# Performance work log

Measured on AMD Instinct MI355X. Metric: run time of the kernel, lower is better.

The kernel has to match this reference:

```python
import math
import jax, jax.numpy as jnp
from jax import lax
import numpy as np

D_MODEL = 2048
BATCH = 4
SEQ = 4096
DEPTH = 2

CTX_LEN = 256
GRID_W = 64
NORM_EPS = 1e-6

HY_WIDTH = D_MODEL
HY_EMB = 33
HY_BANDS = (HY_EMB - 1) // 2
HY_FILTER_HIDDEN = 64
HY_FAST_DECAY_PCT = 0.3
HY_SLOW_DECAY_PCT = 1.5
HY_DECAY_TARGET = 1e-2

RET_HEADS = 8
RET_QK_DIM = D_MODEL // RET_HEADS
RET_V_DIM = 2 * D_MODEL // RET_HEADS
RET_QK_WIDTH = RET_HEADS * RET_QK_DIM
RET_V_WIDTH = RET_HEADS * RET_V_DIM
RET_CHUNK = 128
ROPE_BASE = 10000.0

SPLIT_SIZES = (RET_QK_WIDTH, RET_QK_WIDTH, RET_V_WIDTH, RET_V_WIDTH, 3 * HY_WIDTH, HY_WIDTH, 2 * D_MODEL)
IN_WIDTH = sum(SPLIT_SIZES)
ADA_WIDTH = 3 * D_MODEL


def rmsnorm(x, g):
    xf = x.astype(jnp.float32)
    y = xf * lax.rsqrt(jnp.mean(xf * xf, axis=-1, keepdims=True) + NORM_EPS)
    return (y * g.astype(jnp.float32)).astype(x.dtype)


def ada_modulation(cond, ada_w, ada_b):
    mod = jax.nn.silu(cond) @ ada_w + ada_b
    return jnp.split(mod, 3, axis=-1)


def short_conv(u, w, b):
    L = u.shape[1]
    up = jnp.pad(u, ((0, 0), (1, 1), (0, 0)))
    return up[:, 0:L] * w[0] + up[:, 1:L + 1] * w[1] + up[:, 2:L + 2] * w[2] + b


def hyena_filters(L, w1, b1, w2, b2, w3, b3, freq, w_out):
    t = jnp.linspace(0.0, 1.0, L, dtype=jnp.float32)[:, None]
    ang = 2.0 * math.pi * jnp.arange(L, dtype=jnp.float32)[:, None] / L
    f = jnp.linspace(1e-4, HY_BANDS - 1, HY_BANDS, dtype=jnp.float32)[None, :]
    z = jnp.concatenate([t, jnp.cos(f * ang), -jnp.sin(f * ang)], axis=-1).astype(w1.dtype)
    h = jnp.sin(freq * (z @ w1 + b1))
    h = jnp.sin(freq * (h @ w2 + b2))
    h = jnp.sin(freq * (h @ w3 + b3))
    h = (h @ w_out).astype(jnp.float32)
    max_decay = math.log(HY_DECAY_TARGET) / HY_FAST_DECAY_PCT
    min_decay = math.log(HY_DECAY_TARGET) / HY_SLOW_DECAY_PCT
    deltas = jnp.abs(jnp.linspace(min_decay, max_decay, HY_WIDTH, dtype=jnp.float32))
    window = jnp.exp(-t * deltas[None, :])
    return h[:, :HY_WIDTH] * window, h[:, HY_WIDTH:] * window


def fft_long_conv(u, hf, hb):
    L, C = hf.shape
    k = jnp.concatenate([hf, jnp.zeros((1, C), jnp.float32), hb[1:][::-1]], axis=0)
    kf = jnp.fft.rfft(k, n=2 * L, axis=0)
    uf = jnp.fft.rfft(u.astype(jnp.float32), n=2 * L, axis=1)
    y = jnp.fft.irfft(uf * kf[None], n=2 * L, axis=1)[:, :L]
    return y.astype(u.dtype)


def to_heads(u, d):
    B, L, _ = u.shape
    return u.reshape(B, L, RET_HEADS, d).transpose(0, 2, 1, 3).astype(jnp.float32)


def rotary_2d(u, row, col):
    dh = u.shape[-1]
    half, quarter = dh // 2, dh // 4
    inv = 1.0 / (ROPE_BASE ** (jnp.arange(quarter, dtype=jnp.float32) / quarter))

    def rot(part, pos):
        a = pos[:, None] * inv[None, :]
        cos, sin = jnp.cos(a), jnp.sin(a)
        p1, p2 = part[..., :quarter], part[..., quarter:]
        return jnp.concatenate([p1 * cos - p2 * sin, p1 * sin + p2 * cos], axis=-1)

    return jnp.concatenate([rot(u[..., :half], row), rot(u[..., half:], col)], axis=-1)


def retention_scan(q, k, v, log_gamma, s0):
    B, H, L, _ = q.shape
    dv = v.shape[-1]
    n = L // RET_CHUNK

    def chunks(u):
        return u.reshape(B, H, n, RET_CHUNK, u.shape[-1]).transpose(2, 0, 1, 3, 4)

    idx = jnp.arange(RET_CHUNK, dtype=jnp.float32)
    lg = log_gamma.astype(jnp.float32)[:, None]
    diff = idx[:, None] - idx[None, :]
    inner_decay = jnp.where(diff >= 0, jnp.exp(lg[:, :, None] * jnp.maximum(diff, 0.0)), 0.0)
    q_decay = jnp.exp(lg * (idx + 1.0))[:, :, None]
    k_decay = jnp.exp(lg * (RET_CHUNK - 1.0 - idx))[:, :, None]
    chunk_decay = jnp.exp(lg * RET_CHUNK)[:, :, None]

    def step(s, blk):
        qi, ki, vi = blk
        scores = jnp.einsum('bhqd,bhkd->bhqk', qi, ki) * inner_decay
        o = jnp.einsum('bhqk,bhkv->bhqv', scores, vi) + jnp.einsum('bhqd,bhdv->bhqv', qi * q_decay, s)
        s = s * chunk_decay + jnp.einsum('bhkd,bhkv->bhdv', ki * k_decay, vi)
        return s, o

    s, o = lax.scan(step, s0, (chunks(q), chunks(k), chunks(v)))
    return o.transpose(1, 2, 0, 3, 4).reshape(B, H, L, dv), s


def head_rmsnorm(o):
    return o * lax.rsqrt(jnp.mean(o * o, axis=-1, keepdims=True) + NORM_EPS)


def mixer(h, rope_pos, s0_f, s0_b, w_in, conv_w, conv_b, f_w1, f_b1, f_w2, f_b2, f_w3, f_b3,
          f_freq, f_wout, hy_bias, log_decay, w_hy_out, w_ret_out, w_o):
    B, L, _ = h.shape
    points = np.cumsum(SPLIT_SIZES)[:-1].tolist()
    q, k, v, ret_gate, hy_in, hy_gate, merge_gate = jnp.split(h @ w_in, points, axis=-1)

    hf, hb = hyena_filters(L, f_w1, f_b1, f_w2, f_b2, f_w3, f_b3, f_freq, f_wout)
    hv, hx0, hx1 = jnp.split(short_conv(hy_in, conv_w, conv_b), 3, axis=-1)
    hv = hv * hx1
    hv = fft_long_conv(hv, hf, hb) + hy_bias * hv
    hy_y = hv * hx0

    q = to_heads(q, RET_QK_DIM)
    k = to_heads(k, RET_QK_DIM) * (RET_QK_DIM ** -0.5)
    v = to_heads(v, RET_V_DIM)
    if rope_pos is not None:
        q = rotary_2d(q, rope_pos[0], rope_pos[1])
        k = rotary_2d(k, rope_pos[0], rope_pos[1])
    o_f, s_f = retention_scan(q, k, v, log_decay[0], s0_f)
    o_b, s_b = retention_scan(jnp.flip(q, 2), jnp.flip(k, 2), jnp.flip(v, 2), log_decay[1], s0_b)
    o = head_rmsnorm(o_f + jnp.flip(o_b, 2))
    ret_y = o.transpose(0, 2, 1, 3).reshape(B, L, RET_V_WIDTH).astype(h.dtype)

    g_hy, g_ret = jnp.split(merge_gate, 2, axis=-1)
    hy_out = (hy_y * jax.nn.silu(hy_gate)) @ w_hy_out
    ret_out = (ret_y * jax.nn.silu(ret_gate)) @ w_ret_out
    out = (jax.nn.sigmoid(g_hy) * hy_out + jax.nn.sigmoid(g_ret) * ret_out) @ w_o
    return out, s_f, s_b


def context_states(h_ctx, w_in, log_decay):
    kv = h_ctx @ w_in[:, RET_QK_WIDTH:2 * RET_QK_WIDTH + RET_V_WIDTH]
    k, v = jnp.split(kv, [RET_QK_WIDTH], axis=-1)
    k = to_heads(k, RET_QK_DIM) * (RET_QK_DIM ** -0.5)
    v = to_heads(v, RET_V_DIM)
    L = k.shape[2]
    pos = jnp.arange(L, dtype=jnp.float32)
    w_f = jnp.exp(log_decay[0][:, None] * (L - 1.0 - pos))
    w_b = jnp.exp(log_decay[1][:, None] * pos)
    s_f = jnp.einsum('bhld,hl,bhlv->bhdv', k, w_f, v)
    s_b = jnp.einsum('bhld,hl,bhlv->bhdv', k, w_b, v)
    return s_f, s_b


def setup_inputs(seed: int = 0) -> dict:
    key = jax.random.key(seed)
    ks = jax.random.split(key, 24)
    f32 = jnp.float32

    def nrm(k, shape, s):
        return jax.random.normal(k, shape, f32) * s

    base_decay = np.log(-np.log(1.0 - 2.0 ** (-5.0 - np.arange(RET_HEADS)))).astype(np.float32)
    return {
        "x": nrm(ks[0], (BATCH, SEQ, D_MODEL), 1.0),
        "c": nrm(ks[1], (BATCH, D_MODEL), 1.0),
        "ctx": nrm(ks[2], (BATCH, CTX_LEN, D_MODEL), 1.0),
        "c_ctx": nrm(ks[3], (D_MODEL,), 1.0),
        "ln_g": 1.0 + nrm(ks[4], (DEPTH, D_MODEL), 0.02),
        "ada_w": nrm(ks[5], (DEPTH, D_MODEL, ADA_WIDTH), 0.5 * D_MODEL ** -0.5),
        "ada_b": nrm(ks[6], (DEPTH, ADA_WIDTH), 0.02),
        "w_in": nrm(ks[7], (DEPTH, D_MODEL, IN_WIDTH), D_MODEL ** -0.5),
        "hy_conv_w": nrm(ks[8], (DEPTH, 3, 3 * HY_WIDTH), 3.0 ** -0.5),
        "hy_conv_b": nrm(ks[9], (DEPTH, 3 * HY_WIDTH), 0.02),
        "hy_filt_w1": nrm(ks[10], (DEPTH, HY_EMB, HY_FILTER_HIDDEN), HY_EMB ** -0.5),
        "hy_filt_b1": nrm(ks[11], (DEPTH, HY_FILTER_HIDDEN), 0.02),
        "hy_filt_w2": nrm(ks[12], (DEPTH, HY_FILTER_HIDDEN, HY_FILTER_HIDDEN), HY_FILTER_HIDDEN ** -0.5),
        "hy_filt_b2": nrm(ks[13], (DEPTH, HY_FILTER_HIDDEN), 0.02),
        "hy_filt_w3": nrm(ks[14], (DEPTH, HY_FILTER_HIDDEN, HY_FILTER_HIDDEN), HY_FILTER_HIDDEN ** -0.5),
        "hy_filt_b3": nrm(ks[15], (DEPTH, HY_FILTER_HIDDEN), 0.02),
        "hy_filt_freq": 1.0 + nrm(ks[16], (DEPTH, HY_FILTER_HIDDEN), 0.02),
        "hy_filt_wout": nrm(ks[17], (DEPTH, HY_FILTER_HIDDEN, 2 * HY_WIDTH), 0.2 * HY_FILTER_HIDDEN ** -0.5),
        "hy_bias": nrm(ks[18], (DEPTH, HY_WIDTH), 0.1),
        "ret_decay": jnp.asarray(base_decay)[None, None, :] + nrm(ks[19], (DEPTH, 2, RET_HEADS), 0.01),
        "w_hy_out": nrm(ks[20], (DEPTH, HY_WIDTH, D_MODEL), HY_WIDTH ** -0.5),
        "w_ret_out": nrm(ks[21], (DEPTH, RET_V_WIDTH, D_MODEL), RET_V_WIDTH ** -0.5),
        "w_o": nrm(ks[22], (DEPTH, D_MODEL, D_MODEL), D_MODEL ** -0.5),
        "final_g": 1.0 + nrm(ks[23], (D_MODEL,), 0.02),
    }


def reference(x, c, ctx, c_ctx, ln_g, ada_w, ada_b, w_in, hy_conv_w, hy_conv_b, hy_filt_w1,
              hy_filt_b1, hy_filt_w2, hy_filt_b2, hy_filt_w3, hy_filt_b3, hy_filt_freq,
              hy_filt_wout, hy_bias, ret_decay, w_hy_out, w_ret_out, w_o, final_g):
    B, L, _ = x.shape
    rows = L // GRID_W
    row = jnp.repeat(jnp.arange(rows, dtype=jnp.float32), GRID_W)
    col = jnp.tile(jnp.arange(GRID_W, dtype=jnp.float32), rows)
    zero_state = jnp.zeros((B, RET_HEADS, RET_QK_DIM, RET_V_DIM), jnp.float32)

    for i in range(DEPTH):
        log_decay = -jnp.exp(ret_decay[i].astype(jnp.float32))
        mixer_params = (w_in[i], hy_conv_w[i], hy_conv_b[i], hy_filt_w1[i], hy_filt_b1[i],
                        hy_filt_w2[i], hy_filt_b2[i], hy_filt_w3[i], hy_filt_b3[i],
                        hy_filt_freq[i], hy_filt_wout[i], hy_bias[i], log_decay,
                        w_hy_out[i], w_ret_out[i], w_o[i])

        sh_c, sc_c, g_c = ada_modulation(c_ctx[None, None, :], ada_w[i], ada_b[i])
        h_ctx = rmsnorm(ctx, ln_g[i]) * (1.0 + sc_c) + sh_c
        if i < DEPTH - 1:
            out_c, s_ctx_f, s_ctx_b = mixer(h_ctx, None, zero_state, zero_state, *mixer_params)
            ctx_next = ctx + g_c * out_c
        else:
            s_ctx_f, s_ctx_b = context_states(h_ctx, w_in[i], log_decay)
            ctx_next = ctx

        sh, sc, g = ada_modulation(c[:, None, :], ada_w[i], ada_b[i])
        h = rmsnorm(x, ln_g[i]) * (1.0 + sc) + sh
        out, _, _ = mixer(h, (row, col), s_ctx_f, s_ctx_b, *mixer_params)
        x = x + g * out
        ctx = ctx_next

    return rmsnorm(x, final_g)
```

## Files before the change

### kernel.hip

```cpp
#include <hip/hip_runtime.h>
#include <hip/hip_cooperative_groups.h>
#include <cstdio>
namespace cg = cooperative_groups;
#ifndef PROBE
#define PROBE 0
#endif

typedef unsigned short bf16_t;
typedef short bf16x8 __attribute__((ext_vector_type(8)));
typedef float f32x4 __attribute__((ext_vector_type(4)));
typedef float f32x16 __attribute__((ext_vector_type(16)));
typedef unsigned u32x4 __attribute__((ext_vector_type(4)));
typedef unsigned u32x2 __attribute__((ext_vector_type(2)));
typedef short s16x4 __attribute__((ext_vector_type(4)));
#define DI __device__ __forceinline__

DI int otid(int wid) { int t; asm volatile("v_mbcnt_lo_u32_b32 %0, -1, 0\n\tv_mbcnt_hi_u32_b32 %0, -1, %0" : "=v"(t)); return wid * 64 + t; }
DI float wsum(float v, int lane) {
#pragma unroll
  for (int o = 32; o > 0; o >>= 1) v += __int_as_float(__builtin_amdgcn_ds_bpermute((lane ^ o) << 2, __float_as_int(v)));
  return v; }
DI float bf2f(bf16_t u) { return __uint_as_float(((unsigned)u) << 16); }
typedef __bf16 bf16v2 __attribute__((ext_vector_type(2)));
typedef float f32v2 __attribute__((ext_vector_type(2)));
DI unsigned pk2(float lo, float hi) { f32v2 v = {lo, hi}; bf16v2 b = __builtin_convertvector(v, bf16v2); return __builtin_bit_cast(unsigned, b); }
DI bf16_t f2bf(float f) { return (bf16_t)(pk2(f, 0.f) & 0xffffu); }
DI float lo2f(unsigned u) { return __uint_as_float(u << 16); }
DI float hi2f(unsigned u) { return __uint_as_float(u & 0xffff0000u); }
DI float sigmoidf_(float v) { return 1.f / (1.f + __expf(-v)); }
DI float siluf_(float v) { return v / (1.f + __expf(-v)); }

constexpr int DM = 2048, NB = 4, SEQ = 4096, CTXL = 256, NLAT = NB * SEQ, NCTX = NB * CTXL, MT = NLAT + NCTX;
constexpr int INW = 24576, NH = 8, DK = 256, DV = 512, TT = SEQ + CTXL;
constexpr int LOFF = 4128, GLEN = 8320;      constexpr size_t G_LAYER = ((size_t)2048 * 8320 * 2 + 255) & ~(size_t)255;
constexpr int USTR = 6560;

constexpr size_t AL(size_t x) { return (x + 255) & ~(size_t)255; }
constexpr size_t OFF_WTIN = 0;
constexpr size_t OFF_WTHY = OFF_WTIN + AL((size_t)INW * DM * 2);
constexpr size_t OFF_WTRET = OFF_WTHY + AL((size_t)DM * DM * 2);
constexpr size_t OFF_WTO = OFF_WTRET + AL((size_t)DM * 4096 * 2);
constexpr size_t OFF_G = OFF_WTO + AL((size_t)DM * DM * 2);
constexpr size_t OFF_GC = OFF_G + 2 * AL((size_t)DM * GLEN * 2);
constexpr size_t OFF_MOD = OFF_GC + AL((size_t)DM * 512 * 4);
constexpr size_t OFF_H = OFF_MOD + AL((size_t)2 * 5 * 6144 * 4);
constexpr size_t OFF_PQ = OFF_H + AL((size_t)MT * DM * 2);
constexpr size_t OFF_PK = OFF_PQ + AL((size_t)MT * DM * 2);
constexpr size_t OFF_PV = OFF_PK + AL((size_t)MT * DM * 2);
constexpr size_t OFF_PRG = OFF_PV + AL((size_t)MT * 4096 * 2);
constexpr size_t OFF_PHY = OFF_PRG + AL((size_t)MT * 4096 * 2);
constexpr size_t OFF_PHG = OFF_PHY + AL((size_t)MT * 6144 * 2);
constexpr size_t OFF_PMG = OFF_PHG + AL((size_t)MT * DM * 2);
constexpr size_t OFF_KT = OFF_PMG + AL((size_t)MT * 4096 * 2);
constexpr size_t OFF_VT = OFF_KT + AL((size_t)NB * NH * DK * TT * 2);
constexpr size_t OFF_UT = OFF_VT + AL((size_t)NB * NH * DV * TT * 2);
constexpr size_t OFF_UTC = OFF_UT + AL((size_t)DM * NB * SEQ * 2);
constexpr size_t OFF_HV = OFF_UTC + AL((size_t)DM * NB * CTXL * 2);
constexpr size_t OFF_HX0 = OFF_HV + AL((size_t)MT * DM * 2);
constexpr size_t OFF_CTXR = OFF_HX0 + AL((size_t)MT * DM * 2);
constexpr size_t OFF_BAR = OFF_CTXR + AL((size_t)NCTX * DM * 4);
constexpr size_t WS_NEED = OFF_BAR + AL((size_t)3456 * 4);
constexpr size_t OFF_OF = OFF_KT, OFF_OB = OFF_PHY, OFF_T1 = OFF_PHY + AL((size_t)MT * 4096 * 2);

struct Params {
  const float *x, *c, *ctx, *c_ctx, *ln_g, *ada_w, *ada_b, *w_in, *conv_w, *conv_b, *fw1, *fb1, *fw2, *fb2, *fw3, *fb3, *ffreq, *fwout, *hy_bias, *ret_decay, *w_hy_out, *w_ret_out, *w_o, *final_g;
  float* out;
  unsigned char* ws;
  int wid, pad_;
};


#define XB_TMO      128
#define XB_XCNT(j)  (256  + 64 * (j))
#define XB_XSUB(j)  (1280 + 64 * (j))
#define XB_XGEN(j)  (2304 + 64 * (j))
#define XB_TOP      3328
#define XB_TOPGEN   3392
#define XCD_BAR_WORDS 3456
#define XB_SPIN_CAP (1u << 18)
#define XLAS __attribute__((address_space(3)))
DI unsigned xb_ld(unsigned* p)              { return __hip_atomic_load(p, __ATOMIC_RELAXED, __HIP_MEMORY_SCOPE_AGENT); }
DI unsigned xb_add(unsigned* p, unsigned v) { return __hip_atomic_fetch_add(p, v, __ATOMIC_RELAXED, __HIP_MEMORY_SCOPE_AGENT); }
DI unsigned xb_xcc_id() { return (unsigned)__builtin_amdgcn_s_getreg((3 << 11) | 20) & 0xFu; }
#define XB_SPIN(cond, bar) do { unsigned _sp = 0; while (cond) { __builtin_amdgcn_s_sleep(1); \
    if ((++_sp & 255u) == 0u) { if (xb_ld(&(bar)[XB_TMO])) break; if (_sp > XB_SPIN_CAP) { atomicAdd(&(bar)[XB_TMO], 1u); break; } } } } while (0)
struct XcdBarrier { unsigned* bar; unsigned x; volatile XLAS unsigned* st; };
DI XcdBarrier xcd_barrier_post(unsigned* bar, volatile XLAS unsigned* st, bool leader) {
    XcdBarrier b; b.bar = bar; b.x = xb_xcc_id(); b.st = st;
    if (leader) (void)xb_add(&bar[XB_XCNT(b.x)], 1u);
    return b;
}
DI void xcd_barrier_complete(unsigned* bar, unsigned x, unsigned& nloc, unsigned& nx) {
    const unsigned G = gridDim.x * gridDim.y * gridDim.z;
    unsigned sum, cnt, mine, sp = 0u;
    for (;;) {
        sum = 0u; cnt = 0u; mine = 0u;
#pragma unroll
        for (unsigned j = 0; j < 16; ++j) { const unsigned c = xb_ld(&bar[XB_XCNT(j)]); sum += c; cnt += (c > 0u) ? 1u : 0u; mine = (j == x) ? c : mine; }
        if (sum == G) break;
        __builtin_amdgcn_s_sleep(1);
        if ((++sp & 255u) == 0u) { if (xb_ld(&bar[XB_TMO])) break; if (sp > XB_SPIN_CAP) { atomicAdd(&bar[XB_TMO], 1u); break; } }
    }
    nloc = mine > 0u ? mine : 1u; nx = cnt > 0u ? cnt : 1u;
}
DI void xcd_barrier(const XcdBarrier& b, bool leader) {
    asm volatile("s_waitcnt vmcnt(0)" ::: "memory");
    __syncthreads();
    if (leader) {
        unsigned* bar = b.bar;
        __builtin_amdgcn_s_waitcnt(0);
        unsigned nloc = b.st[0], nx = b.st[1];
        if (nloc == 0u) { xcd_barrier_complete(bar, b.x, nloc, nx); b.st[0] = nloc; b.st[1] = nx; }
        const unsigned old = xb_add(&bar[XB_XSUB(b.x)], 1u);
        const unsigned gen = old / nloc;
// ... 101 lines not shown
            PG8_LDB(B0, 1, 0); PG8_SCHED; PG8_LDA(At, 1, 0); PG8_STAGE(PG8_SA(0, 1), a2 + hstep, voffA);
            PG8_WAIT_L(8); PG8_BAR; PG8_WAIT_L(0); PG8_MMA(0, 0, At, B0); PG8_BAR; PG8_SCHED;
            PG8_LDB(B1, 1, 1); PG8_STAGE(PG8_SB(1, 0), b3, voffB);
            PG8_BAR; PG8_WAIT_L(0); PG8_MMA(0, 1, At, B1); PG8_BAR;
            PG8_LDA(At, 1, 1); PG8_STAGE(PG8_SA(1, 0), a3, voffA);
            PG8_BAR; PG8_WAIT_L(0); PG8_MMA(1, 0, At, B0); PG8_BAR; PG8_SCHED;
            PG8_STAGE(PG8_SB(1, 1), b3 + hstep, voffB);
            PG8_WAIT_V(6); PG8_BAR; PG8_MMA(1, 1, At, B1); PG8_BAR;
        }
        if constexpr (!Epi::AFTER_DRAIN) { E(acc, cur, wr, wc, fr, fq); S.done(cur); }
        if (!has_next) break;
#pragma unroll
        for (int a = 0; a < 2; ++a)
#pragma unroll
            for (int b = 0; b < 2; ++b)
#pragma unroll
                for (int m = 0; m < 4; ++m)
#pragma unroll
                    for (int n = 0; n < 2; ++n) acc[a][b][m][n] = (f32x4){0.f, 0.f, 0.f, 0.f};
        cur = nxt; cA = nA; cB = nB; ++ui;
    }
    PG8_WAIT_V(0);
    if (wr == 0) PG8_BAR;
    PG8_BAR;
    if constexpr (Epi::AFTER_DRAIN) { E.fused(acc, cur, wr, wc, fr, fq, lds, wid, lane); S.done(cur); }
#undef PG8_SA
#undef PG8_SB
#undef PG8_STAGE
#undef PG8_LDA
#undef PG8_LDB
#undef PG8_MMA

#undef PG8_WAIT_V
#undef PG8_WAIT_L
#undef PG8_BAR
#undef PG8_SCHED
}
}

struct EpiG1 {
  static constexpr bool PERM = true, AFTER_DRAIN = false;
  unsigned char* ws;
  DI void operator()(const f32x4 (&acc)[2][2][4][2], const pg8::Unit& u, int wr, int wc, int fr, int fq) const {
    const int pn = u.pn; size_t off; int ld, c0;
    if (pn < 8) { off = OFF_PQ; ld = 2048; c0 = pn * 256; }
    else if (pn < 16) { off = OFF_PK; ld = 2048; c0 = (pn - 8) * 256; }
    else if (pn < 32) { off = OFF_PV; ld = 4096; c0 = (pn - 16) * 256; }
    else if (pn < 48) { off = OFF_PRG; ld = 4096; c0 = (pn - 32) * 256; }
    else if (pn < 72) { off = OFF_PHY; ld = 6144; c0 = (pn - 48) * 256; }
    else if (pn < 80) { off = OFF_PHG; ld = 2048; c0 = (pn - 72) * 256; }
    else { off = OFF_PMG; ld = 4096; c0 = (pn - 80) * 256; }
    bf16_t* base = (bf16_t*)(ws + off);
    const int row0 = u.pm * 256 + wr * 64 + fr, col0 = c0 + wc * 32 + 8 * fq;
#pragma unroll
    for (int ai = 0; ai < 2; ++ai)
#pragma unroll
      for (int m = 0; m < 4; ++m) { bf16_t* rowp = base + (size_t)(row0 + ai * 128 + m * 16) * ld + col0;
#pragma unroll
        for (int bj = 0; bj < 2; ++bj) { const f32x4 v0 = acc[ai][bj][m][0], v1 = acc[ai][bj][m][1];
          u32x4 o; o[0] = pk2(v0[0], v0[1]); o[1] = pk2(v0[2], v0[3]); o[2] = pk2(v1[0], v1[1]); o[3] = pk2(v1[2], v1[3]);
          *(u32x4*)(rowp + bj * 128) = o; } }
  }
};
template <int SECOND> struct EpiG23 {
  static constexpr bool PERM = true, AFTER_DRAIN = false;
  unsigned char* ws;
  DI void operator()(const f32x4 (&acc)[2][2][4][2], const pg8::Unit& u, int wr, int wc, int fr, int fq) const {
    bf16_t* T1 = (bf16_t*)(ws + OFF_T1); const bf16_t* MG = (const bf16_t*)(ws + OFF_PMG) + (SECOND ? 2048 : 0);
    const int row0 = u.pm * 256 + wr * 64 + fr, col0 = u.pn * 256 + wc * 32 + 8 * fq;
#pragma unroll
    for (int ai = 0; ai < 2; ++ai)
#pragma unroll
      for (int m = 0; m < 4; ++m) { const size_t row = (size_t)(row0 + ai * 128 + m * 16);
#pragma unroll
        for (int bj = 0; bj < 2; ++bj) { const int col = col0 + bj * 128;
          const u32x4 g = *(const u32x4*)(MG + row * 4096 + col);
          const f32x4 v0 = acc[ai][bj][m][0], v1 = acc[ai][bj][m][1];
          float r[8];
          r[0] = sigmoidf_(lo2f(g[0])) * v0[0]; r[1] = sigmoidf_(hi2f(g[0])) * v0[1]; r[2] = sigmoidf_(lo2f(g[1])) * v0[2]; r[3] = sigmoidf_(hi2f(g[1])) * v0[3];
          r[4] = sigmoidf_(lo2f(g[2])) * v1[0]; r[5] = sigmoidf_(hi2f(g[2])) * v1[1]; r[6] = sigmoidf_(lo2f(g[3])) * v1[2]; r[7] = sigmoidf_(hi2f(g[3])) * v1[3];
          if (SECOND) { const u32x4 t = *(const u32x4*)(T1 + row * 2048 + col);
            r[0] += lo2f(t[0]); r[1] += hi2f(t[0]); r[2] += lo2f(t[1]); r[3] += hi2f(t[1]); r[4] += lo2f(t[2]); r[5] += hi2f(t[2]); r[6] += lo2f(t[3]); r[7] += hi2f(t[3]); }
          u32x4 o; o[0] = pk2(r[0], r[1]); o[1] = pk2(r[2], r[3]); o[2] = pk2(r[4], r[5]); o[3] = pk2(r[6], r[7]);
          *(u32x4*)(T1 + row * 2048 + col) = o; } }
  }
};
struct EpiG4 {
  static constexpr bool PERM = false, AFTER_DRAIN = false;
  const float* xin; const float* cin; float* xout; float* cout; const float* mod;
  DI void operator()(const f32x4 (&acc)[2][2][4][2], const pg8::Unit& u, int wr, int wc, int fr, int fq) const {
    const int row0 = u.pm * 256 + wr * 64 + fr, col0 = u.pn * 256 + wc * 32 + 4 * fq;
#pragma unroll
    for (int ai = 0; ai < 2; ++ai)
#pragma unroll
      for (int m = 0; m < 4; ++m) { const int row = row0 + ai * 128 + m * 16;
        const float* src; float* dst; const float* gate;
        if (row < NLAT) { src = xin + (size_t)row * 2048; dst = xout + (size_t)row * 2048; gate = mod + (row >> 12) * 6144 + 4096; }
        else { src = cin + (size_t)(row - NLAT) * 2048; dst = cout + (size_t)(row - NLAT) * 2048; gate = mod + 4 * 6144 + 4096; }
#pragma unroll
        for (int bj = 0; bj < 2; ++bj)
#pragma unroll
          for (int n = 0; n < 2; ++n) { const int col = col0 + bj * 128 + n * 16;
            const f32x4 xv = *(const f32x4*)(src + col), gv = *(const f32x4*)(gate + col);
            *(f32x4*)(dst + col) = xv + gv * acc[ai][bj][m][n]; } }
  }
};

__device__ void phase_mod(const Params& p, unsigned char* shm) {
  float* sc = (float*)shm; float* red = sc + 5 * 2048;
  const int tid = otid(p.wid);
  for (int i = tid; i < 5 * 2048; i += 512) { const int j = i >> 11, k = i & 2047; const float v = (j < 4) ? p.c[j * 2048 + k] : p.c_ctx[k]; sc[i] = v / (1.f + expf(-v)); }
  __syncthreads();
  float* mod = (float*)(p.ws + OFF_MOD);
  const int cq = tid & 7, ks = tid >> 3;
  for (int it = blockIdx.x; it < 384; it += gridDim.x) {
    const int l = it / 192, nb = (it % 192) * 32;
    const float* W = p.ada_w + (size_t)l * 2048 * 6144 + nb + cq * 4;
    float acc[5][4];
#pragma unroll
    for (int j = 0; j < 5; ++j) { acc[j][0] = 0.f; acc[j][1] = 0.f; acc[j][2] = 0.f; acc[j][3] = 0.f; }
#pragma unroll 4
    for (int kk = 0; kk < 32; ++kk) { const int k = ks * 32 + kk; const float4 w = *(const float4*)(W + (size_t)k * 6144);
#pragma unroll
      for (int j = 0; j < 5; ++j) { const float s = sc[j * 2048 + k]; acc[j][0] += s * w.x; acc[j][1] += s * w.y; acc[j][2] += s * w.z; acc[j][3] += s * w.w; } }
#pragma unroll
    for (int j = 0; j < 5; ++j)
#pragma unroll
      for (int e = 0; e < 4; ++e) red[ks * 160 + j * 32 + cq * 4 + e] = acc[j][e];
    __syncthreads();
    if (tid < 160) { float s = 0.f; for (int q = 0; q < 64; ++q) s += red[q * 160 + tid]; const int j = tid >> 5, n = nb + (tid & 31); mod[(l * 5 + j) * 6144 + n] = s + p.ada_b[l * 6144 + n]; }
    __syncthreads();
  }
}

__device__ void cvt_group(int wid, const float* W, bf16_t* Wt, int K, int N, int k0, int n0, float scale, float* tile) {
  const int tid = otid(wid);
  float4 v[8];
#pragma unroll
  for (int q = 0; q < 4; ++q)
#pragma unroll
    for (int rr = 0; rr < 2; ++rr) { const int k = (tid >> 4) + 32 * rr, n = (tid & 15) * 4; v[q * 2 + rr] = *(const float4*)(W + (size_t)(k0 + q * 64 + k) * N + n0 + n); }
#pragma unroll
  for (int q = 0; q < 4; ++q)
#pragma unroll
    for (int rr = 0; rr < 2; ++rr) { const int k = (tid >> 4) + 32 * rr, n = (tid & 15) * 4; float* t = tile + q * 4160 + k * 65 + n; const float4 x = v[q * 2 + rr]; t[0] = x.x; t[1] = x.y; t[2] = x.z; t[3] = x.w; }
  __syncthreads();
#pragma unroll
  for (int q = 0; q < 4; ++q) { const int n = tid >> 3, k8 = (tid & 7) * 8; const float* t = tile + q * 4160; u32x4 o;
#pragma unroll
    for (int e = 0; e < 4; ++e) o[e] = pk2(t[(k8 + 2 * e) * 65 + n] * scale, t[(k8 + 2 * e + 1) * 65 + n] * scale);
    *(u32x4*)(Wt + (size_t)(n0 + n) * K + k0 + q * 64 + k8) = o; }
  __syncthreads();
}
__device__ void phase_cvt(const Params& p, int l, unsigned char* shm) {
  float* tile = (float*)shm;
  for (int it = blockIdx.x; it < 4096; it += gridDim.x) {
    if (it < 3072) { const int kg = it & 7, n0 = (it >> 3) * 64;
      cvt_group(p.wid, p.w_in + (size_t)l * DM * INW, (bf16_t*)(p.ws + OFF_WTIN), DM, INW, kg * 256, n0, (n0 >= 2048 && n0 < 4096) ? 0.0625f : 1.f, tile); }
    else if (it < 3328) { const int e = it - 3072; cvt_group(p.wid, p.w_hy_out + (size_t)l * DM * DM, (bf16_t*)(p.ws + OFF_WTHY), DM, DM, (e & 7) * 256, (e >> 3) * 64, 1.f, tile); }
    else if (it < 3840) { const int e = it - 3328; cvt_group(p.wid, p.w_ret_out + (size_t)l * 4096 * DM, (bf16_t*)(p.ws + OFF_WTRET), 4096, DM, (e & 15) * 256, (e >> 4) * 64, 1.f, tile); }
    else { const int e = it - 3840; cvt_group(p.wid, p.w_o + (size_t)l * DM * DM, (bf16_t*)(p.ws + OFF_WTO), DM, DM, (e & 7) * 256, (e >> 3) * 64, 1.f, tile); }
  }
}

__device__ void filt_item(const Params& p, int l, int Ls, int T, bool isctx, unsigned char* shm) {
  float* z = (float*)shm; float* ha = z + 17 * 36; float* hb = ha + 17 * 64;
  const int tid = otid(p.wid);
  const float* w1 = p.fw1 + l * 33 * 64; const float* b1 = p.fb1 + l * 64; const float* w2 = p.fw2 + l * 4096; const float* b2 = p.fb2 + l * 64;
  const float* w3 = p.fw3 + l * 4096; const float* b3 = p.fb3 + l * 64; const float* fq = p.ffreq + l * 64; const float* wout = p.fwout + (size_t)l * 64 * 4096;
  for (int i = tid; i < 17 * 33; i += 512) { const int pl = i / 33, f = i % 33; int pp = T * 16 + pl; if (pp > Ls - 1) pp = Ls - 1;
    float val;
    if (f == 0) val = (float)pp / (float)(Ls - 1);
    else { const int j = (f - 1) & 15; const float fj = 1e-4f + (float)j * ((15.f - 1e-4f) / 15.f); const float ang = 6.283185307179586f * (float)pp / (float)Ls; const float a = fj * ang; val = (f <= 16) ? cosf(a) : -sinf(a); }
    z[pl * 36 + f] = val; }
  __syncthreads();
  for (int idx = tid; idx < 17 * 16; idx += 512) { const int pl = idx >> 4, j0 = (idx & 15) * 4; float a[4] = {0.f, 0.f, 0.f, 0.f};
#pragma unroll 3
    for (int k = 0; k < 33; ++k) { const float v = z[pl * 36 + k]; const float4 w = *(const float4*)(w1 + k * 64 + j0); a[0] += v * w.x; a[1] += v * w.y; a[2] += v * w.z; a[3] += v * w.w; }
#pragma unroll
    for (int e = 0; e < 4; ++e) ha[pl * 64 + j0 + e] = sinf(fq[j0 + e] * (a[e] + b1[j0 + e])); }
  __syncthreads();
  for (int idx = tid; idx < 17 * 16; idx += 512) { const int pl = idx >> 4, j0 = (idx & 15) * 4; float a[4] = {0.f, 0.f, 0.f, 0.f};
#pragma unroll 4
    for (int k = 0; k < 64; ++k) { const float v = ha[pl * 64 + k]; const float4 w = *(const float4*)(w2 + k * 64 + j0); a[0] += v * w.x; a[1] += v * w.y; a[2] += v * w.z; a[3] += v * w.w; }
#pragma unroll
    for (int e = 0; e < 4; ++e) hb[pl * 64 + j0 + e] = sinf(fq[j0 + e] * (a[e] + b2[j0 + e])); }
  __syncthreads();
  for (int idx = tid; idx < 17 * 16; idx += 512) { const int pl = idx >> 4, j0 = (idx & 15) * 4; float a[4] = {0.f, 0.f, 0.f, 0.f};
#pragma unroll 4
    for (int k = 0; k < 64; ++k) { const float v = hb[pl * 64 + k]; const float4 w = *(const float4*)(w3 + k * 64 + j0); a[0] += v * w.x; a[1] += v * w.y; a[2] += v * w.z; a[3] += v * w.w; }
#pragma unroll
    for (int e = 0; e < 4; ++e) ha[pl * 64 + j0 + e] = sinf(fq[j0 + e] * (a[e] + b3[j0 + e])); }
  __syncthreads();
  const int c2 = tid * 8; const bool isb = c2 >= 2048; const int cb = c2 & 2047;
  const float mind = logf(0.01f) / 1.5f, maxd = logf(0.01f) / 0.3f;
  bf16_t* G = (bf16_t*)(p.ws + OFF_G + (size_t)l * G_LAYER); float* GC = (float*)(p.ws + OFF_GC);
  for (int pgh = 0; pgh < 4; ++pgh) {
    const int pg = pgh >> 1, c4 = c2 + (pgh & 1) * 4;
    const int plb = pg * 8 + (isb ? 0 : 1);
    float acc[8][4];
#pragma unroll
    for (int e = 0; e < 8; ++e) { acc[e][0] = 0.f; acc[e][1] = 0.f; acc[e][2] = 0.f; acc[e][3] = 0.f; }
#pragma unroll 8
    for (int k = 0; k < 64; ++k) { const float4 wa = *(const float4*)(wout + k * 4096 + c4);
#pragma unroll
      for (int e = 0; e < 8; ++e) { const float h = ha[(plb + e) * 64 + k]; acc[e][0] += h * wa.x; acc[e][1] += h * wa.y; acc[e][2] += h * wa.z; acc[e][3] += h * wa.w; } }
    const int pp0 = T * 16 + plb;
#pragma unroll
    for (int cc = 0; cc < 4; ++cc) { const int c = (c4 & 2047) + cc; const float delta = fabsf(mind + (float)c * ((maxd - mind) / 2047.f));
      float v[8];
#pragma unroll
      for (int e = 0; e < 8; ++e) { const int pp = pp0 + e; v[e] = (pp < Ls) ? acc[e][cc] * __expf(-((float)pp / (float)(Ls - 1)) * delta) : 0.f; }
      if (!isctx) {
        bf16_t* Gc = G + (size_t)c * GLEN;
        if (isb) {
          if (pp0 == 0) { for (int e = 1; e < 8; ++e) Gc[LOFF + e] = f2bf(v[e]); }
          else { u32x4 o; o[0] = pk2(v[0], v[1]); o[1] = pk2(v[2], v[3]); o[2] = pk2(v[4], v[5]); o[3] = pk2(v[6], v[7]); *(u32x4*)(Gc + LOFF + pp0) = o; }
        } else {
          u32x4 o; o[0] = pk2(v[7], v[6]); o[1] = pk2(v[5], v[4]); o[2] = pk2(v[3], v[2]); o[3] = pk2(v[1], v[0]); *(u32x4*)(Gc + LOFF - pp0 - 7) = o;
        }
      } else {
        float* Gc = GC + (size_t)c * 512;
#pragma unroll
        for (int e = 0; e < 8; ++e) { const int pp = pp0 + e; if (isb) { if (pp >= 1 && pp < Ls) Gc[256 - pp] = v[e]; } else { if (pp < Ls) Gc[256 + pp] = v[e]; } }
      }
    }
  }
  if (T == 0 && !isb) {
#pragma unroll 1
    for (int cc = 0; cc < 8; ++cc) { float a = 0.f;
#pragma unroll 4
      for (int k = 0; k < 64; ++k) a += ha[k] * wout[k * 4096 + c2 + cc];
      if (!isctx) G[(size_t)(cb + cc) * GLEN + LOFF] = f2bf(a); else GC[(size_t)(cb + cc) * 512 + 256] = a; }
  }
  __syncthreads();
}
__device__ void phase_filters(const Params& p, unsigned char* shm) {
  for (int it = blockIdx.x; it < 528; it += gridDim.x) { if (it < 512) filt_item(p, it >> 8, SEQ, it & 255, false, shm); else filt_item(p, 0, CTXL, it - 512, true, shm); }
}

__device__ void phase_norm(const Params& p, int l) {
  const int lane = otid(p.wid) & 63, gw = blockIdx.x * 8 + (otid(p.wid) >> 6), nw = gridDim.x * 8;
  const float* mod = (const float*)(p.ws + OFF_MOD) + (size_t)l * 5 * 6144; const float* lng = p.ln_g + l * 2048;
  bf16_t* H = (bf16_t*)(p.ws + OFF_H);
  for (int r = gw; r < MT; r += nw) {
    const float* src; int j;
    if (r < NLAT) { src = (l == 0 ? p.x : p.out) + (size_t)r * 2048; j = r >> 12; }
    else { src = (l == 0 ? p.ctx : (const float*)(p.ws + OFF_CTXR)) + (size_t)(r - NLAT) * 2048; j = 4; }
    const float* sh = mod + j * 6144; const float* sc = sh + 2048;
    float4 v[8]; float ss = 0.f;
#pragma unroll
    for (int i = 0; i < 8; ++i) { v[i] = *(const float4*)(src + i * 256 + lane * 4); ss += v[i].x * v[i].x + v[i].y * v[i].y + v[i].z * v[i].z + v[i].w * v[i].w; }
    ss = wsum(ss, lane);
    const float rs = rsqrtf(ss * (1.f / 2048.f) + 1e-6f);
#pragma unroll
    for (int i = 0; i < 8; ++i) { const int col = i * 256 + lane * 4; const float4 g = *(const float4*)(lng + col), a = *(const float4*)(sc + col), b = *(const float4*)(sh + col);
      u32x2 o; o[0] = pk2(v[i].x * rs * g.x * (1.f + a.x) + b.x, v[i].y * rs * g.y * (1.f + a.y) + b.y); o[1] = pk2(v[i].z * rs * g.z * (1.f + a.z) + b.z, v[i].w * rs * g.w * (1.f + a.w) + b.w);
      *(u32x2*)(H + (size_t)r * 2048 + col) = o; }
  }
}
__device__ void phase_final(const Params& p) {
  const int lane = otid(p.wid) & 63, gw = blockIdx.x * 8 + (otid(p.wid) >> 6), nw = gridDim.x * 8;
  for (int r = gw; r < NLAT; r += nw) {
    float* src = p.out + (size_t)r * 2048; float4 v[8]; float ss = 0.f;
#pragma unroll
    for (int i = 0; i < 8; ++i) { v[i] = *(const float4*)(src + i * 256 + lane * 4); ss += v[i].x * v[i].x + v[i].y * v[i].y + v[i].z * v[i].z + v[i].w * v[i].w; }
    ss = wsum(ss, lane);
    const float rs = rsqrtf(ss * (1.f / 2048.f) + 1e-6f);
#pragma unroll
    for (int i = 0; i < 8; ++i) { const int col = i * 256 + lane * 4; const float4 g = *(const float4*)(p.final_g + col); float4 o; o.x = v[i].x * rs * g.x; o.y = v[i].y * rs * g.y; o.z = v[i].z * rs * g.z; o.w = v[i].w * rs * g.w; *(float4*)(src + col) = o; }
  }
}

DI void tok_tile(int tk, int& b, int& t0, bool& isctx) { if (tk < 256) { b = tk >> 6; t0 = (tk & 63) * 64; isctx = false; } else { b = (tk - 256) >> 2; t0 = ((tk - 256) & 3) * 64; isctx = true; } }
DI int tok_row(int b, int t, bool isctx) { return isctx ? NLAT + b * CTXL + t : b * SEQ + t; }

__device__ void phase_prep(const Params& p, int l, unsigned char* shm, int mask) {
  const int tid = otid(p.wid), lane = tid & 63;
  float2* cs = (float2*)shm;
  unsigned char* reg2 = shm + 32768;
  for (int i = tid; i < 4096; i += 512) { const int pos = i >> 6, j = i & 63; const float inv = 1.f / powf(10000.f, (float)j / 64.f); float s, c; sincosf((float)pos * inv, &s, &c); cs[i] = make_float2(c, s); }
  __syncthreads();
  if (mask & 1) { const int gw = blockIdx.x * 8 + (tid >> 6), nw = gridDim.x * 8;
#pragma unroll 1
    for (int r = gw; r < 2 * NLAT; r += nw) { const int rr = r >> 1; const int t = rr & 4095, rp = t >> 6, cp = t & 63;
      bf16_t* row = (bf16_t*)(p.ws + ((r & 1) ? OFF_PK : OFF_PQ)) + (size_t)rr * 2048;
#pragma unroll
      for (int e = 0; e < 2; ++e) { const int cmb = lane + 64 * e, hh = cmb >> 4, hf = (cmb >> 3) & 1, j8 = (cmb & 7) * 8; bf16_t* q = row + hh * 256 + hf * 128 + j8;
        const u32x4 a = *(const u32x4*)q, bq = *(const u32x4*)(q + 64); const float2* cp2 = cs + (hf ? cp : rp) * 64 + j8; u32x4 oa, ob;
#pragma unroll
        for (int w = 0; w < 4; ++w) { const float2 v0 = cp2[2 * w], v1 = cp2[2 * w + 1]; const float p10 = lo2f(a[w]), p11 = hi2f(a[w]), p20 = lo2f(bq[w]), p21 = hi2f(bq[w]);
          oa[w] = pk2(p10 * v0.x - p20 * v0.y, p11 * v1.x - p21 * v1.y); ob[w] = pk2(p10 * v0.y + p20 * v0.x, p11 * v1.y + p21 * v1.x); }
        *(u32x4*)q = oa; *(u32x4*)(q + 64) = ob; } } }
  if (mask & 4) { float* in = (float*)reg2;
    bf16_t* ut = (bf16_t*)(reg2 + 3 * 66 * 64 * 4);
    const bf16_t* PHY = (const bf16_t*)(p.ws + OFF_PHY); bf16_t* HV = (bf16_t*)(p.ws + OFF_HV); bf16_t* HX0 = (bf16_t*)(p.ws + OFF_HX0);
    const float* cw = p.conv_w + (size_t)l * 3 * 6144; const float* cb = p.conv_b + (size_t)l * 6144;
    const int nit = ((l == 0) ? 272 : 256) * 32;
    u32x4 pre[4];
#define PC_DECODE(it_) const int tk = (it_) >> 5, c0 = ((it_) & 31) * 64; int b, t0; bool isctx; tok_tile(tk, b, t0, isctx); const int Ls = isctx ? CTXL : SEQ; const int row0 = tok_row(b, t0, isctx);
#define PC_LOAD(it_) do { PC_DECODE(it_) _Pragma("unroll") for (int e = 0; e < 4; ++e) { const int id = tid + 512 * e; const int pi = id / 528, rem = id % 528, rr = rem >> 3, pc = rem & 7; const int t = t0 - 1 + rr; \
        u32x4 v; v[0] = 0u; v[1] = 0u; v[2] = 0u; v[3] = 0u; if (id < 1584 && t >= 0 && t < Ls) v = *(const u32x4*)(PHY + (size_t)(row0 - 1 + rr) * 6144 + pi * 2048 + c0 + pc * 8); pre[e] = v; } } while (0)
    if ((int)blockIdx.x < nit) PC_LOAD((int)blockIdx.x);
    for (int it = blockIdx.x; it < nit; it += gridDim.x) {
      PC_DECODE(it) (void)Ls;
#pragma unroll
      for (int e = 0; e < 4; ++e) { const int id = tid + 512 * e; if (id < 1584) { const int pi = id / 528, rem = id % 528, rr = rem >> 3, pc = rem & 7; const u32x4 v = pre[e];
        float* d = in + (pi * 66 + rr) * 64 + pc * 8;
        *(float4*)d = make_float4(lo2f(v[0]), hi2f(v[0]), lo2f(v[1]), hi2f(v[1])); *(float4*)(d + 4) = make_float4(lo2f(v[2]), hi2f(v[2]), lo2f(v[3]), hi2f(v[3])); } }
      if (it + (int)gridDim.x < nit) PC_LOAD(it + (int)gridDim.x);
      __syncthreads();
      { const int cg8 = (tid & 7) * 8, tok = tid >> 3;
        float cv[3][8];
#pragma unroll
        for (int pi = 0; pi < 3; ++pi) { const float* wp = cw + pi * 2048 + c0 + cg8;
          const float4 ba = *(const float4*)(cb + pi * 2048 + c0 + cg8), bb = *(const float4*)(cb + pi * 2048 + c0 + cg8 + 4);
          cv[pi][0] = ba.x; cv[pi][1] = ba.y; cv[pi][2] = ba.z; cv[pi][3] = ba.w; cv[pi][4] = bb.x; cv[pi][5] = bb.y; cv[pi][6] = bb.z; cv[pi][7] = bb.w;
#pragma unroll
          for (int k = 0; k < 3; ++k) { const float4 wa = *(const float4*)(wp + k * 6144), wb = *(const float4*)(wp + k * 6144 + 4);
            const float* ip = in + (pi * 66 + tok + k) * 64 + cg8; const float4 xa = *(const float4*)ip, xb = *(const float4*)(ip + 4);
            cv[pi][0] += xa.x * wa.x; cv[pi][1] += xa.y * wa.y; cv[pi][2] += xa.z * wa.z; cv[pi][3] += xa.w * wa.w; cv[pi][4] += xb.x * wb.x; cv[pi][5] += xb.y * wb.y; cv[pi][6] += xb.z * wb.z; cv[pi][7] += xb.w * wb.w; } }
        u32x4 hvp, hxp;
#pragma unroll
        for (int e = 0; e < 4; ++e) { hvp[e] = pk2(cv[0][2 * e] * cv[2][2 * e], cv[0][2 * e + 1] * cv[2][2 * e + 1]); hxp[e] = pk2(cv[1][2 * e], cv[1][2 * e + 1]); }
        *(u32x4*)(HV + (size_t)(row0 + tok) * 2048 + c0 + cg8) = hvp; *(u32x4*)(HX0 + (size_t)(row0 + tok) * 2048 + c0 + cg8) = hxp;
#pragma unroll
        for (int e = 0; e < 4; ++e) { ut[(cg8 + 2 * e) * 66 + tok] = (bf16_t)(hvp[e] & 0xffffu); ut[(cg8 + 2 * e + 1) * 66 + tok] = (bf16_t)(hvp[e] >> 16); } }
      __syncthreads();
      { const int c = tid >> 3, pc = tid & 7; u32x4 o;
#pragma unroll
        for (int e = 0; e < 4; ++e) o[e] = (unsigned)ut[c * 66 + pc * 8 + 2 * e] | ((unsigned)ut[c * 66 + pc * 8 + 2 * e + 1] << 16);
        bf16_t* dst = isctx ? (bf16_t*)(p.ws + OFF_UTC) + ((size_t)(c0 + c) * NB + b) * CTXL + t0 + pc * 8 : (bf16_t*)(p.ws + OFF_UT) + ((size_t)(c0 + c) * NB + b) * SEQ + t0 + pc * 8;
        *(u32x4*)dst = o; }
    }
    __syncthreads();
#undef PC_DECODE
#undef PC_LOAD
  }
}

__device__ void phase_post(const Params& p, int l, unsigned char* shm, int mask) {
  const int tid = otid(p.wid), lane = tid & 63;
  const bf16_t* HV = (const bf16_t*)(p.ws + OFF_HV); const bf16_t* HX0 = (const bf16_t*)(p.ws + OFF_HX0); const bf16_t* PHG = (const bf16_t*)(p.ws + OFF_PHG);
  bf16_t* AH = (bf16_t*)(p.ws + OFF_H); const float* hbias = p.hy_bias + l * 2048;
  if (mask & 1) { float* yt = (float*)shm;
    const bf16_t* UT = (const bf16_t*)(p.ws + OFF_UT);
// ... 287 lines not shown
```

Baseline: 7.384 ms.

## Fuse RoPE into input-projection GEMM epilogue via permuted weight columns

RoPE on Q and K moves out of the separate prep pass into the first GEMM's epilogue. The w_in columns for Q and K are permuted during weight conversion so that each lane holds both rotation partners in its accumulators. A cos/sin table is precomputed once into the workspace. The aim is to drop a full read-modify-write of the Q and K buffers and its phase. Separately, the Hyena filter MLP weights are staged in shared memory, and filt_item is force-inlined.

Result: no change. 7.307 ms (-1.1%).

```diff
diff --git a/kernel.hip b/kernel.hip
--- a/kernel.hip
+++ b/kernel.hip
@@ -59,7 +59,8 @@
 constexpr size_t OFF_HX0 = OFF_HV + AL((size_t)MT * DM * 2);
 constexpr size_t OFF_CTXR = OFF_HX0 + AL((size_t)MT * DM * 2);
 constexpr size_t OFF_BAR = OFF_CTXR + AL((size_t)NCTX * DM * 4);
-constexpr size_t WS_NEED = OFF_BAR + AL((size_t)3456 * 4);
+constexpr size_t OFF_CS = OFF_BAR + AL((size_t)3456 * 4);
+constexpr size_t WS_NEED = OFF_CS + AL((size_t)4096 * 8);
 constexpr size_t OFF_OF = OFF_KT, OFF_OB = OFF_PHY, OFF_T1 = OFF_PHY + AL((size_t)MT * 4096 * 2);
 
 struct Params {
@@ -267,12 +268,18 @@
     else { off = OFF_PMG; ld = 4096; c0 = (pn - 80) * 256; }
     bf16_t* base = (bf16_t*)(ws + off);
     const int row0 = u.pm * 256 + wr * 64 + fr, col0 = c0 + wc * 32 + 8 * fq;
+    const bool rope = (pn < 16) && (u.pm < 64);
+    const float4* CS = (const float4*)(ws + OFF_CS) + (wc * 4 + fq) * 2;
 #pragma unroll
     for (int ai = 0; ai < 2; ++ai)
 #pragma unroll
-      for (int m = 0; m < 4; ++m) { bf16_t* rowp = base + (size_t)(row0 + ai * 128 + m * 16) * ld + col0;
-#pragma unroll
-        for (int bj = 0; bj < 2; ++bj) { const f32x4 v0 = acc[ai][bj][m][0], v1 = acc[ai][bj][m][1];
+      for (int m = 0; m < 4; ++m) { const int row = row0 + ai * 128 + m * 16; bf16_t* rowp = base + (size_t)row * ld + col0;
+#pragma unroll
+        for (int bj = 0; bj < 2; ++bj) { f32x4 v0 = acc[ai][bj][m][0], v1 = acc[ai][bj][m][1];
+          if (rope) { const int t = row & 4095, pos = bj ? (t & 63) : (t >> 6); const float4 ca = CS[pos * 32], cb = CS[pos * 32 + 1];
+            const f32x4 a = v0, b = v1;
+            v0[0] = a[0] * ca.x - b[0] * ca.y; v1[0] = a[0] * ca.y + b[0] * ca.x; v0[1] = a[1] * ca.z - b[1] * ca.w; v1[1] = a[1] * ca.w + b[1] * ca.z;
+            v0[2] = a[2] * cb.x - b[2] * cb.y; v1[2] = a[2] * cb.y + b[2] * cb.x; v0[3] = a[3] * cb.z - b[3] * cb.w; v1[3] = a[3] * cb.w + b[3] * cb.z; }
           u32x4 o; o[0] = pk2(v0[0], v0[1]); o[1] = pk2(v0[2], v0[3]); o[2] = pk2(v1[0], v1[1]); o[3] = pk2(v1[2], v1[3]);
           *(u32x4*)(rowp + bj * 128) = o; } }
   }
@@ -326,6 +333,7 @@
   const int tid = otid(p.wid);
   for (int i = tid; i < 5 * 2048; i += 512) { const int j = i >> 11, k = i & 2047; const float v = (j < 4) ? p.c[j * 2048 + k] : p.c_ctx[k]; sc[i] = v / (1.f + expf(-v)); }
   __syncthreads();
+  { const int i = blockIdx.x * 512 + tid; if (i < 4096) { const int pos = i >> 6, j = i & 63; const float inv = 1.f / powf(10000.f, (float)j / 64.f); float sn, cn; sincosf((float)pos * inv, &sn, &cn); ((float2*)(p.ws + OFF_CS))[i] = make_float2(cn, sn); } }
   float* mod = (float*)(p.ws + OFF_MOD);
   const int cq = tid & 7, ks = tid >> 3;
   for (int it = blockIdx.x; it < 384; it += gridDim.x) {
@@ -348,13 +356,15 @@
   }
 }
 
-__device__ void cvt_group(int wid, const float* W, bf16_t* Wt, int K, int N, int k0, int n0, float scale, float* tile) {
+__device__ void cvt_group(int wid, const float* W, bf16_t* Wt, int K, int N, int k0, int n0, float scale, float* tile, bool perm) {
   const int tid = otid(wid);
   float4 v[8];
+  int nsrc = n0 + (tid & 15) * 4;
+  if (perm) { const int pc = (n0 & 255) + (tid & 15) * 4, r = pc & 127; nsrc = (n0 & ~255) + (pc & 128) + (r >> 3) * 4 + 64 * ((r >> 2) & 1); }
 #pragma unroll
   for (int q = 0; q < 4; ++q)
 #pragma unroll
-    for (int rr = 0; rr < 2; ++rr) { const int k = (tid >> 4) + 32 * rr, n = (tid & 15) * 4; v[q * 2 + rr] = *(const float4*)(W + (size_t)(k0 + q * 64 + k) * N + n0 + n); }
+    for (int rr = 0; rr < 2; ++rr) { const int k = (tid >> 4) + 32 * rr; v[q * 2 + rr] = *(const float4*)(W + (size_t)(k0 + q * 64 + k) * N + nsrc); }
 #pragma unroll
   for (int q = 0; q < 4; ++q)
 #pragma unroll
@@ -371,18 +381,22 @@
   float* tile = (float*)shm;
   for (int it = blockIdx.x; it < 4096; it += gridDim.x) {
     if (it < 3072) { const int kg = it & 7, n0 = (it >> 3) * 64;
-      cvt_group(p.wid, p.w_in + (size_t)l * DM * INW, (bf16_t*)(p.ws + OFF_WTIN), DM, INW, kg * 256, n0, (n0 >= 2048 && n0 < 4096) ? 0.0625f : 1.f, tile); }
-    else if (it < 3328) { const int e = it - 3072; cvt_group(p.wid, p.w_hy_out + (size_t)l * DM * DM, (bf16_t*)(p.ws + OFF_WTHY), DM, DM, (e & 7) * 256, (e >> 3) * 64, 1.f, tile); }
-    else if (it < 3840) { const int e = it - 3328; cvt_group(p.wid, p.w_ret_out + (size_t)l * 4096 * DM, (bf16_t*)(p.ws + OFF_WTRET), 4096, DM, (e & 15) * 256, (e >> 4) * 64, 1.f, tile); }
-    else { const int e = it - 3840; cvt_group(p.wid, p.w_o + (size_t)l * DM * DM, (bf16_t*)(p.ws + OFF_WTO), DM, DM, (e & 7) * 256, (e >> 3) * 64, 1.f, tile); }
-  }
-}
-
-__device__ void filt_item(const Params& p, int l, int Ls, int T, bool isctx, unsigned char* shm) {
+      cvt_group(p.wid, p.w_in + (size_t)l * DM * INW, (bf16_t*)(p.ws + OFF_WTIN), DM, INW, kg * 256, n0, (n0 >= 2048 && n0 < 4096) ? 0.0625f : 1.f, tile, n0 < 4096); }
+    else if (it < 3328) { const int e = it - 3072; cvt_group(p.wid, p.w_hy_out + (size_t)l * DM * DM, (bf16_t*)(p.ws + OFF_WTHY), DM, DM, (e & 7) * 256, (e >> 3) * 64, 1.f, tile, false); }
+    else if (it < 3840) { const int e = it - 3328; cvt_group(p.wid, p.w_ret_out + (size_t)l * 4096 * DM, (bf16_t*)(p.ws + OFF_WTRET), 4096, DM, (e & 15) * 256, (e >> 4) * 64, 1.f, tile, false); }
+    else { const int e = it - 3840; cvt_group(p.wid, p.w_o + (size_t)l * DM * DM, (bf16_t*)(p.ws + OFF_WTO), DM, DM, (e & 7) * 256, (e >> 3) * 64, 1.f, tile, false); }
+  }
+}
+
+DI void filt_item(const Params& p, int l, int Ls, int T, bool isctx, unsigned char* shm) {
   float* z = (float*)shm; float* ha = z + 17 * 36; float* hb = ha + 17 * 64;
   const int tid = otid(p.wid);
   const float* w1 = p.fw1 + l * 33 * 64; const float* b1 = p.fb1 + l * 64; const float* w2 = p.fw2 + l * 4096; const float* b2 = p.fb2 + l * 64;
   const float* w3 = p.fw3 + l * 4096; const float* b3 = p.fb3 + l * 64; const float* fq = p.ffreq + l * 64; const float* wout = p.fwout + (size_t)l * 64 * 4096;
+  float* w1s = z + 2816; float* w2s = w1s + 2112; float* w3s = w2s + 4096;
+  { const float4 a0 = ((const float4*)w2)[tid], a1 = ((const float4*)w2)[tid + 512], b0 = ((const float4*)w3)[tid], b1 = ((const float4*)w3)[tid + 512];
+    const float4 c0 = ((const float4*)w1)[tid]; float4 c1 = c0; if (tid < 16) c1 = ((const float4*)w1)[tid + 512];
+    ((float4*)w2s)[tid] = a0; ((float4*)w2s)[tid + 512] = a1; ((float4*)w3s)[tid] = b0; ((float4*)w3s)[tid + 512] = b1; ((float4*)w1s)[tid] = c0; if (tid < 16) ((float4*)w1s)[tid + 512] = c1; }
   for (int i = tid; i < 17 * 33; i += 512) { const int pl = i / 33, f = i % 33; int pp = T * 16 + pl; if (pp > Ls - 1) pp = Ls - 1;
     float val;
     if (f == 0) val = (float)pp / (float)(Ls - 1);
@@ -391,19 +405,19 @@
   __syncthreads();
   for (int idx = tid; idx < 17 * 16; idx += 512) { const int pl = idx >> 4, j0 = (idx & 15) * 4; float a[4] = {0.f, 0.f, 0.f, 0.f};
 #pragma unroll 3
-    for (int k = 0; k < 33; ++k) { const float v = z[pl * 36 + k]; const float4 w = *(const float4*)(w1 + k * 64 + j0); a[0] += v * w.x; a[1] += v * w.y; a[2] += v * w.z; a[3] += v * w.w; }
+    for (int k = 0; k < 33; ++k) { const float v = z[pl * 36 + k]; const float4 w = *(const float4*)(w1s + k * 64 + j0); a[0] += v * w.x; a[1] += v * w.y; a[2] += v * w.z; a[3] += v * w.w; }
 #pragma unroll
     for (int e = 0; e < 4; ++e) ha[pl * 64 + j0 + e] = sinf(fq[j0 + e] * (a[e] + b1[j0 + e])); }
   __syncthreads();
   for (int idx = tid; idx < 17 * 16; idx += 512) { const int pl = idx >> 4, j0 = (idx & 15) * 4; float a[4] = {0.f, 0.f, 0.f, 0.f};
 #pragma unroll 4
-    for (int k = 0; k < 64; ++k) { const float v = ha[pl * 64 + k]; const float4 w = *(const float4*)(w2 + k * 64 + j0); a[0] += v * w.x; a[1] += v * w.y; a[2] += v * w.z; a[3] += v * w.w; }
+    for (int k = 0; k < 64; ++k) { const float v = ha[pl * 64 + k]; const float4 w = *(const float4*)(w2s + k * 64 + j0); a[0] += v * w.x; a[1] += v * w.y; a[2] += v * w.z; a[3] += v * w.w; }
 #pragma unroll
     for (int e = 0; e < 4; ++e) hb[pl * 64 + j0 + e] = sinf(fq[j0 + e] * (a[e] + b2[j0 + e])); }
   __syncthreads();
   for (int idx = tid; idx < 17 * 16; idx += 512) { const int pl = idx >> 4, j0 = (idx & 15) * 4; float a[4] = {0.f, 0.f, 0.f, 0.f};
 #pragma unroll 4
-    for (int k = 0; k < 64; ++k) { const float v = hb[pl * 64 + k]; const float4 w = *(const float4*)(w3 + k * 64 + j0); a[0] += v * w.x; a[1] += v * w.y; a[2] += v * w.z; a[3] += v * w.w; }
+    for (int k = 0; k < 64; ++k) { const float v = hb[pl * 64 + k]; const float4 w = *(const float4*)(w3s + k * 64 + j0); a[0] += v * w.x; a[1] += v * w.y; a[2] += v * w.z; a[3] += v * w.w; }
 #pragma unroll
     for (int e = 0; e < 4; ++e) ha[pl * 64 + j0 + e] = sinf(fq[j0 + e] * (a[e] + b3[j0 + e])); }
   __syncthreads();
@@ -451,7 +465,7 @@
   __syncthreads();
 }
 __device__ void phase_filters(const Params& p, unsigned char* shm) {
-  for (int it = blockIdx.x; it < 528; it += gridDim.x) { if (it < 512) filt_item(p, it >> 8, SEQ, it & 255, false, shm); else filt_item(p, 0, CTXL, it - 512, true, shm); }
+  for (int it = blockIdx.x; it < 528; it += gridDim.x) { const bool ic = it >= 512; filt_item(p, ic ? 0 : (it >> 8), ic ? CTXL : SEQ, ic ? it - 512 : (it & 255), ic, shm); }
 }
 
 __device__ void phase_norm(const Params& p, int l) {
@@ -492,21 +506,8 @@
 
 __device__ void phase_prep(const Params& p, int l, unsigned char* shm, int mask) {
   const int tid = otid(p.wid), lane = tid & 63;
-  float2* cs = (float2*)shm;
   unsigned char* reg2 = shm + 32768;
-  for (int i = tid; i < 4096; i += 512) { const int pos = i >> 6, j = i & 63; const float inv = 1.f / powf(10000.f, (float)j / 64.f); float s, c; sincosf((float)pos * inv, &s, &c); cs[i] = make_float2(c, s); }
-  __syncthreads();
-  if (mask & 1) { const int gw = blockIdx.x * 8 + (tid >> 6), nw = gridDim.x * 8;
-#pragma unroll 1
-    for (int r = gw; r < 2 * NLAT; r += nw) { const int rr = r >> 1; const int t = rr & 4095, rp = t >> 6, cp = t & 63;
-      bf16_t* row = (bf16_t*)(p.ws + ((r & 1) ? OFF_PK : OFF_PQ)) + (size_t)rr * 2048;
-#pragma unroll
-      for (int e = 0; e < 2; ++e) { const int cmb = lane + 64 * e, hh = cmb >> 4, hf = (cmb >> 3) & 1, j8 = (cmb & 7) * 8; bf16_t* q = row + hh * 256 + hf * 128 + j8;
-        const u32x4 a = *(const u32x4*)q, bq = *(const u32x4*)(q + 64); const float2* cp2 = cs + (hf ? cp : rp) * 64 + j8; u32x4 oa, ob;
-#pragma unroll
-        for (int w = 0; w < 4; ++w) { const float2 v0 = cp2[2 * w], v1 = cp2[2 * w + 1]; const float p10 = lo2f(a[w]), p11 = hi2f(a[w]), p20 = lo2f(bq[w]), p21 = hi2f(bq[w]);
-          oa[w] = pk2(p10 * v0.x - p20 * v0.y, p11 * v1.x - p21 * v1.y); ob[w] = pk2(p10 * v0.y + p20 * v0.x, p11 * v1.y + p21 * v1.x); }
-        *(u32x4*)q = oa; *(u32x4*)(q + 64) = ob; } } }
+  (void)lane;
   if (mask & 4) { float* in = (float*)reg2;
     bf16_t* ut = (bf16_t*)(reg2 + 3 * 66 * 64 * 4);
     const bf16_t* PHY = (const bf16_t*)(p.ws + OFF_PHY); bf16_t* HV = (bf16_t*)(p.ws + OFF_HV); bf16_t* HX0 = (bf16_t*)(p.ws + OFF_HX0);
```
